# Kernel optimization log

Measured on AMD Instinct MI355X. Metric: run time of the kernel, lower is better.

## Reference

```python
"""Hybrid chunk-causal streaming-encoder trunk: DEPTH layers of
[adaLN-modulated RMSNorm -> three parallel token mixers (forgetting attention,
multi-head latent attention, stick-breaking attention) -> per-branch projection
to D_MODEL -> per-channel sigmoid-gated merge -> output projection -> gated residual]
followed by [adaLN-modulated RMSNorm -> SwiGLU FFN -> gated residual], then a final RMSNorm.

Inputs:  x (BATCH, SEQ, D_MODEL) float32, c (BATCH, D_MODEL) float32,
         positions (BATCH, SEQ) int32 absolute frame indices, plus per-layer weights.
Output:  (BATCH, SEQ, D_MODEL).
"""
import jax, jax.numpy as jnp
from jax import lax
import numpy as np

D_MODEL = 1024
BATCH = 8
SEQ = 4096
DEPTH = 2

CHUNK = 64
Q_BLOCK = 128
EPS = 1e-6
HEAD_DIM = 64
FOX_HEADS = 8
FOX_W = FOX_HEADS * HEAD_DIM
SB_HEADS = 8
SB_W = SB_HEADS * HEAD_DIM
MLA_HEADS = 8
MLA_Q_RANK = 384
MLA_KV_RANK = 256
MLA_NOPE = 64
MLA_ROPE = 32
MLA_V = 64
MLA_W = MLA_HEADS * MLA_V
ROPE_BASE = 10000.0
N_BRANCH = 3
D_FF = -(-8 * D_MODEL // (3 * 256)) * 256

SPLIT_WIDTHS = (3 * FOX_W, FOX_HEADS, MLA_Q_RANK, MLA_KV_RANK, MLA_ROPE, 3 * SB_W, N_BRANCH * D_MODEL)
IN_WIDTH = int(sum(SPLIT_WIDTHS))
SPLIT_POINTS = [int(p) for p in np.cumsum(SPLIT_WIDTHS)[:-1]]


def rms_norm(x, g):
    xf = x.astype(jnp.float32)
    y = xf * lax.rsqrt(jnp.mean(xf * xf, axis=-1, keepdims=True) + EPS)
    return (y * g.astype(jnp.float32)).astype(x.dtype)


def rope_tables(positions, dim):
    half = dim // 2
    inv = ROPE_BASE ** (-jnp.arange(half, dtype=jnp.float32) / half)
    ang = positions.astype(jnp.float32)[..., None] * inv
    return jnp.cos(ang), jnp.sin(ang)


def apply_rope(x, cos, sin):
    x1, x2 = jnp.split(x.astype(jnp.float32), 2, axis=-1)
    out = jnp.concatenate([x1 * cos - x2 * sin, x1 * sin + x2 * cos], axis=-1)
    return out.astype(x.dtype)


def to_heads(t, n_heads):
    b, s, w = t.shape
    return t.reshape(b, s, n_heads, w // n_heads).transpose(0, 2, 1, 3)


def merge_heads(t):
    b, h, s, d = t.shape
    return t.transpose(0, 2, 1, 3).reshape(b, s, h * d)


def to_blocks(t):
    b, h, s = t.shape[:3]
    t = t.reshape((b, h, s // Q_BLOCK, Q_BLOCK) + t.shape[3:])
    return jnp.moveaxis(t, 2, 0)


def from_blocks(t):
    nb, b, h, qb = t.shape[:4]
    return jnp.moveaxis(t, 0, 2).reshape((b, h, nb * qb) + t.shape[4:])


def fox_attention(q, k, v, log_f):
    s = q.shape[2]
    scale = q.shape[-1] ** -0.5
    cum = jnp.cumsum(log_f, axis=-1)
    kpos = jnp.arange(s)
    starts = jnp.arange(s // Q_BLOCK) * Q_BLOCK

    def block(args):
        qb, fq, start = args
        qpos = start + jnp.arange(Q_BLOCK)
        logits = jnp.einsum('bhqd,bhkd->bhqk', qb, k, preferred_element_type=jnp.float32) * scale
        logits = logits + fq[..., None] - cum[..., None, :]
        logits = jnp.where(kpos[None, :] <= qpos[:, None], logits, -jnp.inf)
        p = jax.nn.softmax(logits, axis=-1)
        return jnp.einsum('bhqk,bhkd->bhqd', p.astype(v.dtype), v)

    return from_blocks(lax.map(block, (to_blocks(q), to_blocks(cum), starts)))


def mla_attention(q_nope, q_rope, k_nope, k_rope, v):
    s = q_nope.shape[2]
    scale = (MLA_NOPE + MLA_ROPE) ** -0.5
    kchunk = jnp.arange(s) // CHUNK
    starts = jnp.arange(s // Q_BLOCK) * Q_BLOCK

    def block(args):
        qn, qr, start = args
        qchunk = (start + jnp.arange(Q_BLOCK)) // CHUNK
        logits = (jnp.einsum('bhqn,bhkn->bhqk', qn, k_nope, preferred_element_type=jnp.float32)
                  + jnp.einsum('bhqr,bkr->bhqk', qr, k_rope, preferred_element_type=jnp.float32)) * scale
        logits = jnp.where(kchunk[None, :] <= qchunk[:, None], logits, -jnp.inf)
        p = jax.nn.softmax(logits, axis=-1)
        return jnp.einsum('bhqk,bhkv->bhqv', p.astype(v.dtype), v)

    return from_blocks(lax.map(block, (to_blocks(q_nope), to_blocks(q_rope), starts)))


def stick_breaking_attention(q, k, v):
    s = q.shape[2]
    scale = q.shape[-1] ** -0.5
    kpos = jnp.arange(s)
    starts = jnp.arange(s // Q_BLOCK) * Q_BLOCK

    def block(args):
        qb, start = args
        qpos = start + jnp.arange(Q_BLOCK)
        mask = kpos[None, :] < qpos[:, None]
        z = jnp.einsum('bhqd,bhkd->bhqk', qb, k, preferred_element_type=jnp.float32) * scale
        log_beta = jax.nn.log_sigmoid(z)
        log_keep = jnp.where(mask, jax.nn.log_sigmoid(-z), 0.0)
        suffix = lax.cumsum(log_keep, axis=3, reverse=True) - log_keep
        a = jnp.where(mask, jnp.exp(log_beta + suffix), 0.0)
        return jnp.einsum('bhqk,bhkd->bhqd', a.astype(v.dtype), v)

    return from_blocks(lax.map(block, (to_blocks(q), starts)))


def setup_inputs(seed: int = 0) -> dict:
    key = jax.random.key(seed)
    ks = jax.random.split(key, 24)

    def nrm(k, shape, fan_in, gain=1.0):
        return jax.random.normal(k, shape, jnp.float32) * (gain * fan_in ** -0.5)

    def gain(k, shape):
        return 1.0 + 0.1 * jax.random.normal(k, shape, jnp.float32)

    x = jax.random.normal(ks[0], (BATCH, SEQ, D_MODEL), jnp.float32)
    c = jax.random.normal(ks[1], (BATCH, D_MODEL), jnp.float32)
    offs = jax.random.randint(ks[2], (BATCH, 1), 0, 10000, dtype=jnp.int32)
    positions = jnp.arange(SEQ, dtype=jnp.int32)[None, :] + offs
    return {
        "x": x,
        "c": c,
        "positions": positions,
        "g_mix": gain(ks[3], (DEPTH, D_MODEL)),
        "w_ada": nrm(ks[4], (DEPTH, D_MODEL, 6 * D_MODEL), D_MODEL, 0.5),
        "b_ada": 0.01 * jax.random.normal(ks[5], (DEPTH, 6 * D_MODEL), jnp.float32),
        "w_in": nrm(ks[6], (DEPTH, D_MODEL, IN_WIDTH), D_MODEL),
        "b_fox_f": jax.random.uniform(ks[7], (DEPTH, FOX_HEADS), jnp.float32, 1.0, 5.0),
        "g_mla_q": gain(ks[8], (DEPTH, MLA_Q_RANK)),
        "w_mla_uq": nrm(ks[9], (DEPTH, MLA_Q_RANK, MLA_HEADS * (MLA_NOPE + MLA_ROPE)), MLA_Q_RANK),
        "g_mla_kv": gain(ks[10], (DEPTH, MLA_KV_RANK)),
        "w_mla_ukv": nrm(ks[11], (DEPTH, MLA_KV_RANK, MLA_HEADS * (MLA_NOPE + MLA_V)), MLA_KV_RANK),
        "w_o_fox": nrm(ks[12], (DEPTH, FOX_W, D_MODEL), FOX_W),
        "w_o_mla": nrm(ks[13], (DEPTH, MLA_W, D_MODEL), MLA_W),
        "w_o_sb": nrm(ks[14], (DEPTH, SB_W, D_MODEL), SB_W),
        "w_out": nrm(ks[15], (DEPTH, D_MODEL, D_MODEL), D_MODEL),
        "g_ffn": gain(ks[16], (DEPTH, D_MODEL)),
        "w_ffn_gate": nrm(ks[17], (DEPTH, D_MODEL, D_FF), D_MODEL),
        "w_ffn_up": nrm(ks[18], (DEPTH, D_MODEL, D_FF), D_MODEL),
        "w_ffn_down": nrm(ks[19], (DEPTH, D_FF, D_MODEL), D_FF),
        "g_final": gain(ks[20], (D_MODEL,)),
    }


def reference(x, c, positions, g_mix, w_ada, b_ada, w_in, b_fox_f, g_mla_q, w_mla_uq, g_mla_kv,
              w_mla_ukv, w_o_fox, w_o_mla, w_o_sb, w_out, g_ffn, w_ffn_gate, w_ffn_up, w_ffn_down,
              g_final):
    b, s, d = x.shape
    cos, sin = rope_tables(positions, MLA_ROPE)
    cond = jax.nn.silu(c)
    for l in range(DEPTH):
        mod = (cond @ w_ada[l] + b_ada[l]).reshape(b, 6, d)
        sh_a, sc_a, gt_a, sh_f, sc_f, gt_f = [mod[:, i, None, :] for i in range(6)]

        u = rms_norm(x, g_mix[l]) * (1 + sc_a) + sh_a
        proj = u @ w_in[l]
        fox_qkv, fox_f, mla_ql, mla_kvl, mla_kr, sb_qkv, gate_logit = jnp.split(proj, SPLIT_POINTS, axis=-1)

        fq, fk, fv = [to_heads(t, FOX_HEADS) for t in jnp.split(fox_qkv, 3, axis=-1)]
        log_f = jax.nn.log_sigmoid((fox_f + b_fox_f[l]).astype(jnp.float32)).transpose(0, 2, 1)
        y_fox = merge_heads(fox_attention(fq, fk, fv, log_f))

        cq = rms_norm(mla_ql, g_mla_q[l])
        q = to_heads(cq @ w_mla_uq[l], MLA_HEADS)
        q_nope = q[..., :MLA_NOPE]
        q_rope = apply_rope(q[..., MLA_NOPE:], cos[:, None], sin[:, None])
        ckv = rms_norm(mla_kvl, g_mla_kv[l])
        kv = to_heads(ckv @ w_mla_ukv[l], MLA_HEADS)
        k_nope, mla_v = kv[..., :MLA_NOPE], kv[..., MLA_NOPE:]
        k_rope = apply_rope(mla_kr, cos, sin)
        y_mla = merge_heads(mla_attention(q_nope, q_rope, k_nope, k_rope, mla_v))

        sq, sk, sv = [to_heads(t, SB_HEADS) for t in jnp.split(sb_qkv, 3, axis=-1)]
        y_sb = merge_heads(stick_breaking_attention(sq, sk, sv))

        g = jax.nn.sigmoid(gate_logit.astype(jnp.float32)).astype(x.dtype).reshape(b, s, N_BRANCH, d)
        merged = (g[:, :, 0] * (y_fox @ w_o_fox[l])
                  + g[:, :, 1] * (y_mla @ w_o_mla[l])
                  + g[:, :, 2] * (y_sb @ w_o_sb[l]))
        x = x + gt_a * (merged @ w_out[l])

        u = rms_norm(x, g_ffn[l]) * (1 + sc_f) + sh_f
        h = jax.nn.silu(u @ w_ffn_gate[l]) * (u @ w_ffn_up[l])
        x = x + gt_f * (h @ w_ffn_down[l])
    return rms_norm(x, g_final)
```

## Files before the change

### kernel.hip

```cpp
#include <hip/hip_runtime.h>
#include <hip/hip_cooperative_groups.h>
#include <cstdint>
#include <cstdio>
namespace cg = cooperative_groups;

#ifndef MEGA
#define MEGA 1
#endif

typedef unsigned short bf16_t;
typedef short bf16x8 __attribute__((ext_vector_type(8)));
typedef float f32x16 __attribute__((ext_vector_type(16)));
typedef float f32x4 __attribute__((ext_vector_type(4)));
typedef unsigned u32x2 __attribute__((ext_vector_type(2)));
#define DI __device__ __forceinline__
typedef unsigned u32x4 __attribute__((ext_vector_type(4)));
#define GLOAD16(dst, ptr) asm volatile("global_load_dwordx4 %0, %1, off" : "=v"(dst) : "v"(ptr))
#define GLOAD4(dst, ptr)  asm volatile("global_load_dword %0, %1, off" : "=v"(dst) : "v"(ptr))
#define MFMA(a, b, c) __builtin_amdgcn_mfma_f32_32x32x16_bf16((a), (b), (c), 0, 0, 0)

namespace pg8 {
#define PG8_LAS __attribute__((address_space(3)))
typedef unsigned short bf16_t;
typedef short bf16x8 __attribute__((ext_vector_type(8)));
// ... 84 lines not shown
            if constexpr (SP2) {
            PG8_LDB(B0, 0, 0); PG8_LDB(B1, 0, 1); PG8_SCHED; PG8_LDA(At, 0, 0); PG8_STAGE(PG8_SA(1, 1), a1 + hstep, voffA);
            PG8_WAIT_V(8); PG8_WAIT_L(0); PG8_BAR; PG8_MMA(0, 0, At, B0); PG8_MMA(0, 1, At, B1); PG8_BAR; PG8_SCHED;
            PG8_LDA(At, 0, 1); PG8_STAGE(PG8_SB(0, 0), b2, voffB); PG8_STAGE(PG8_SB(0, 1), b2 + hstep, voffB); PG8_STAGE(PG8_SA(0, 0), a2, voffA);
            PG8_WAIT_V(8); PG8_WAIT_L(0); PG8_BAR; PG8_MMA(1, 0, At, B0); PG8_MMA(1, 1, At, B1); PG8_BAR; PG8_SCHED;
            PG8_LDB(B0, 1, 0); PG8_LDB(B1, 1, 1); PG8_SCHED; PG8_LDA(At, 1, 0); PG8_STAGE(PG8_SA(0, 1), a2 + hstep, voffA);
            PG8_WAIT_V(8); PG8_WAIT_L(0); PG8_BAR; PG8_MMA(0, 0, At, B0); PG8_MMA(0, 1, At, B1); PG8_BAR; PG8_SCHED;
            PG8_LDA(At, 1, 1); PG8_STAGE(PG8_SB(1, 0), b3, voffB); PG8_STAGE(PG8_SB(1, 1), b3 + hstep, voffB); PG8_STAGE(PG8_SA(1, 0), a3, voffA);
            PG8_WAIT_V(8); PG8_WAIT_L(0); PG8_BAR; PG8_MMA(1, 0, At, B0); PG8_MMA(1, 1, At, B1); PG8_BAR; PG8_SCHED;
            } else {
            PG8_LDB(B0, 0, 0); PG8_SCHED; PG8_LDA(At, 0, 0); PG8_STAGE(PG8_SA(1, 1), a1 + hstep, voffA);
            PG8_WAIT_L(8); PG8_BAR; PG8_WAIT_L(0); PG8_MMA(0, 0, At, B0); PG8_BAR; PG8_SCHED;
            PG8_LDB(B1, 0, 1); PG8_STAGE(PG8_SB(0, 0), b2, voffB);
            PG8_BAR; PG8_WAIT_L(0); PG8_MMA(0, 1, At, B1); PG8_BAR;
            PG8_LDA(At, 0, 1); PG8_STAGE(PG8_SA(0, 0), a2, voffA);
            PG8_BAR; PG8_WAIT_L(0); PG8_MMA(1, 0, At, B0); PG8_BAR; PG8_SCHED;
            PG8_STAGE(PG8_SB(0, 1), b2 + hstep, voffB);
            PG8_WAIT_V(6); PG8_BAR; PG8_MMA(1, 1, At, B1); PG8_BAR;
            PG8_LDB(B0, 1, 0); PG8_SCHED; PG8_LDA(At, 1, 0); PG8_STAGE(PG8_SA(0, 1), a2 + hstep, voffA);
            PG8_WAIT_L(8); PG8_BAR; PG8_WAIT_L(0); PG8_MMA(0, 0, At, B0); PG8_BAR; PG8_SCHED;
            PG8_LDB(B1, 1, 1); PG8_STAGE(PG8_SB(1, 0), b3, voffB);
            PG8_BAR; PG8_WAIT_L(0); PG8_MMA(0, 1, At, B1); PG8_BAR;
            PG8_LDA(At, 1, 1); PG8_STAGE(PG8_SA(1, 0), a3, voffA);
            PG8_BAR; PG8_WAIT_L(0); PG8_MMA(1, 0, At, B0); PG8_BAR; PG8_SCHED;
            PG8_STAGE(PG8_SB(1, 1), b3 + hstep, voffB);
            PG8_WAIT_V(6); PG8_BAR; PG8_MMA(1, 1, At, B1); PG8_BAR;
            }
        }
        if constexpr (ALIGN_EPI) { if (wr == 0) PG8_BAR; }
        if constexpr (!Epi::AFTER_DRAIN) { E(acc, cur, wr, wc, fr, fq); S.done(cur); }
        if (!has_next) break;
#pragma unroll
        for (int a = 0; a < 2; ++a)
#pragma unroll
            for (int b = 0; b < 2; ++b)
#pragma unroll
                for (int m = 0; m < 4; ++m)
#pragma unroll
                    for (int n = 0; n < 2; ++n) acc[a][b][m][n] = (f32x4){0.f, 0.f, 0.f, 0.f};
        cur = nxt; cA = nA; cB = nB; ++ui;
        if constexpr (ALIGN_EPI) { if (wr == 1) PG8_BAR; }
    }
    PG8_WAIT_V(0);
    if constexpr (!ALIGN_EPI) { if (wr == 0) PG8_BAR; }
    PG8_BAR;
    if constexpr (Epi::AFTER_DRAIN) { E.fused(acc, cur, wr, wc, fr, fq, lds, wid, lane); S.done(cur); }
#undef PG8_SA
#undef PG8_SB
#undef PG8_STAGE
#undef PG8_LDA
#undef PG8_LDB
#undef PG8_MMA
#undef PG8_WAIT_V
#undef PG8_WAIT_L
#undef PG8_BAR
#undef PG8_SCHED
}
}

constexpr int T_TOK = 32768;
constexpr int SEQ = 4096;
constexpr float LOG2E = 1.4426950408889634f;
constexpr float FOX_QS = 0.125f * 1.4426950408889634f;
constexpr float MLA_QS = 0.10206207261596575f * 1.4426950408889634f;
constexpr float EPS = 1e-6f;

constexpr size_t W_IN = 0, W_GATE = 4063232, W_UQ = 7208960, W_UKV = 7503872, W_OF = 7766016, W_OM = 8290304, W_OS = 8814592,
                 W_OUT = 9338880, W_FGU = 10387456, W_FD = 16154624, W_LAYER = 19038208;

constexpr int SMEM_BYTES = 2 * 74752 + 64 + 16;

struct Params {
    const float* x; const float* c; const int* pos;
    const float* g_mix; const float* w_ada; const float* b_ada; const float* w_in; const float* b_fox_f;
    const float* g_mla_q; const float* w_mla_uq; const float* g_mla_kv; const float* w_mla_ukv;
    const float* w_o_fox; const float* w_o_mla; const float* w_o_sb; const float* w_out;
    const float* g_ffn; const float* w_ffn_gate; const float* w_ffn_up; const float* w_ffn_down; const float* g_final;
    float* out;
    bf16_t* wt; float* mod; float* ropetab; float* logf; float* cum;
    bf16_t* u; bf16_t* qf; bf16_t* kf; bf16_t* vtf; bf16_t* qs; bf16_t* ks; bf16_t* vts;
    bf16_t* ql; bf16_t* kvl; bf16_t* kr; bf16_t* qn; bf16_t* qr; bf16_t* kn; bf16_t* vtm;
    bf16_t* merged; bf16_t* h;
    unsigned* bar; float* kmax;
};
typedef const __attribute__((address_space(4))) Params* KargPtr;
#if defined(__HIP_DEVICE_COMPILE__)
__device__ __forceinline__ KargPtr karg() { KargPtr pp = (KargPtr)__builtin_amdgcn_kernarg_segment_ptr(); asm volatile("" : "+s"(pp)); return pp; }
#else
__device__ __forceinline__ KargPtr karg() { return nullptr; }
#endif

__device__ const float ROPE_INV[16] = {1.0f, 0.5623413324356079f, 0.3162277638912201f, 0.17782793939113617f, 0.10000000149011612f, 0.05623413249850273f,
    0.03162277489900589f, 0.017782794311642647f, 0.009999999776482582f, 0.005623413249850273f, 0.003162277629598975f, 0.0017782794311642647f,
    0.0010000000474974513f, 0.000562341301701963f, 0.0003162277571391314f, 0.00017782794020604342f};

typedef __bf16 bf16x2_t __attribute__((ext_vector_type(2)));
typedef float f32x2_t __attribute__((ext_vector_type(2)));
DI unsigned pack_bf16(float lo, float hi) { const f32x2_t v = {lo, hi}; const bf16x2_t b = __builtin_convertvector(v, bf16x2_t); return __builtin_bit_cast(unsigned, b); }
DI bf16_t f2bf(float x) { return (bf16_t)(pack_bf16(x, 0.f) & 0xffffu); }
DI int vhalf() { return __builtin_amdgcn_readfirstlane((int)(threadIdx.x >> 8)); }
DI int tidx() { int t = threadIdx.x & 255; asm volatile("" : "+v"(t)); return t; }
DI int bidx() { int t = __builtin_amdgcn_readfirstlane((int)(blockIdx.x * 2 + (threadIdx.x >> 8))); asm volatile("" : "+s"(t)); return t; }
DI int gdim() { int t = gridDim.x * 2; asm volatile("" : "+s"(t)); return t; }
constexpr int VSMEM = 74752;
constexpr int FLAGS_OFF = 2 * VSMEM;
DI float fexp2(float x) { return __builtin_amdgcn_exp2f(x); }
DI float flog2(float x) { return __builtin_amdgcn_logf(x); }
DI float frcp(float x) { return __builtin_amdgcn_rcpf(x); }
DI float sigmoidf_(float x) { return frcp(1.0f + fexp2(-x * LOG2E)); }

DI bool next_tile(int it, int MT, int NT, int& mt, int& nt) {
    const int perx = gdim() >> 3, xcd = bidx() & 7, slot = bidx() >> 3;
    const long L = ((long)it * 8 + xcd) * perx + slot;
    if (L >= (long)MT * NT) return false;
    const int gsz = 8 * NT; const int grp = (int)(L / gsz), wi = (int)(L % gsz);
    mt = grp * 8 + (wi & 7); nt = wi >> 3; return true;
}

template <int BK>
DI void gemm_mainloop(const bf16_t* A, int lda, const bf16_t* B, int ldb, int K, f32x16 (&acc)[2][2], unsigned char* smem) {
    constexpr int CPR = BK / 8;
    constexpr int RPP = 256 / CPR;
    constexpr int NJ = 128 / RPP;
    constexpr int ROWB = BK * 2 + 16;
    constexpr int OPB = 128 * ROWB;
    constexpr int STB = 2 * OPB;
    constexpr int PASSB = RPP * ROWB;
    const int tid = tidx(), lane = tid & 63, w = tid >> 6, wm = w >> 1, wn = w & 1, r = lane & 31, hh = lane >> 5;
    const int lrow = tid / CPR, lcol = (tid % CPR) * 8;
    const bf16_t* ap = A + (size_t)lrow * lda + lcol;
    const bf16_t* bp = B + (size_t)lrow * ldb + lcol;
    const size_t astep = (size_t)RPP * lda, bstep = (size_t)RPP * ldb;
    const int st_off = lrow * ROWB + (tid % CPR) * 16;
    u32x4 ra0, ra1, ra2, ra3, rb0, rb1, rb2, rb3;
    ra0 = *(const u32x4*)(ap); rb0 = *(const u32x4*)(bp);
    ra1 = *(const u32x4*)(ap + astep); rb1 = *(const u32x4*)(bp + bstep);
    if constexpr (NJ == 4) { ra2 = *(const u32x4*)(ap + 2 * astep); rb2 = *(const u32x4*)(bp + 2 * bstep); ra3 = *(const u32x4*)(ap + 3 * astep); rb3 = *(const u32x4*)(bp + 3 * bstep); }
    else { ra2 = ra0; ra3 = ra0; rb2 = rb0; rb3 = rb0; }
#define GEMM_STAGE(D_) do { unsigned char* d_ = (D_); \
        *(u32x4*)(d_) = ra0; *(u32x4*)(d_ + OPB) = rb0; *(u32x4*)(d_ + PASSB) = ra1; *(u32x4*)(d_ + OPB + PASSB) = rb1; \
        if constexpr (NJ == 4) { *(u32x4*)(d_ + 2 * PASSB) = ra2; *(u32x4*)(d_ + OPB + 2 * PASSB) = rb2; *(u32x4*)(d_ + 3 * PASSB) = ra3; *(u32x4*)(d_ + OPB + 3 * PASSB) = rb3; } } while (0)
    GEMM_STAGE(smem + st_off);
    __syncthreads();
    const int nk = K / BK;
    const int rdA = (wm * 64 + r) * ROWB + hh * 16;
    const int rdB = OPB + (wn * 64 + r) * ROWB + hh * 16;
#define GEMM_FRAGS(KS_, A0_, A1_, B0_, B1_) do { \
        A0_ = *(const bf16x8*)(sa + (KS_) * 32); A1_ = *(const bf16x8*)(sa + 32 * ROWB + (KS_) * 32); \
        B0_ = *(const bf16x8*)(sb + (KS_) * 32); B1_ = *(const bf16x8*)(sb + 32 * ROWB + (KS_) * 32); } while (0)
#define GEMM_MFMA4(A0_, A1_, B0_, B1_) do { \
        acc[0][0] = MFMA(A0_, B0_, acc[0][0]); acc[0][1] = MFMA(A0_, B1_, acc[0][1]); \
        acc[1][0] = MFMA(A1_, B0_, acc[1][0]); acc[1][1] = MFMA(A1_, B1_, acc[1][1]); } while (0)
#define GEMM_COMPUTE(BUF_) do { \
        const unsigned char* sa = smem + (BUF_) * STB + rdA; \
        const unsigned char* sb = smem + (BUF_) * STB + rdB; \
        bf16x8 fa0, fa1, fb0, fb1, ga0, ga1, gb0, gb1; \
        GEMM_FRAGS(0, fa0, fa1, fb0, fb1); \
        GEMM_FRAGS(1, ga0, ga1, gb0, gb1); \
        __builtin_amdgcn_sched_barrier(0); \
        GEMM_MFMA4(fa0, fa1, fb0, fb1); \
        if constexpr (BK == 64) { \
            __builtin_amdgcn_sched_barrier(0); \
            GEMM_FRAGS(2, fa0, fa1, fb0, fb1); \
            __builtin_amdgcn_sched_barrier(0); \
            GEMM_MFMA4(ga0, ga1, gb0, gb1); \
            __builtin_amdgcn_sched_barrier(0); \
            GEMM_FRAGS(3, ga0, ga1, gb0, gb1); \
            __builtin_amdgcn_sched_barrier(0); \
            GEMM_MFMA4(fa0, fa1, fb0, fb1); \
        } \
        __builtin_amdgcn_sched_barrier(0); \
        GEMM_MFMA4(ga0, ga1, gb0, gb1); \
    } while (0)
    for (int kt = 0; kt < nk - 1; ++kt) {
// ... 243 lines not shown
    default: return n;
    }
}

DI void transpose_tile(const float* __restrict__ src, const float* __restrict__ src2, int ld, int K, bf16_t* __restrict__ dst, int map, const float* __restrict__ kscale, int n0, int k0, float* tile) {
    const int tid = tidx(), tx = tid & 63, ty = tid >> 6;
    const int sc = map_col(map, n0 + tx);
    if (map == 5 && (((n0 + tx) >> 4) & 1)) src = src2;
    const int scc = sc < 0 ? 0 : sc;
    const float* sp = src + (size_t)(k0 + ty) * ld + scc;
    float vals[16];
#pragma unroll
    for (int j = 0; j < 16; ++j) vals[j] = sp[(size_t)(4 * j) * ld];
    if (kscale) {
#pragma unroll
        for (int j = 0; j < 16; ++j) vals[j] *= kscale[k0 + ty + 4 * j];
    }
#pragma unroll
    for (int j = 0; j < 16; ++j) tile[(ty + 4 * j) * 65 + tx] = sc < 0 ? 0.f : vals[j];
    __syncthreads();
    const int n = tid >> 2, kq = (tid & 3) * 16;
    unsigned wv[8];
#pragma unroll
    for (int j = 0; j < 8; ++j) wv[j] = pack_bf16(tile[(kq + 2 * j) * 65 + n], tile[(kq + 2 * j + 1) * 65 + n]);
    uint4* d = (uint4*)(dst + (size_t)(n0 + n) * K + k0 + kq);
    d[0] = make_uint4(wv[0], wv[1], wv[2], wv[3]);
    d[1] = make_uint4(wv[4], wv[5], wv[6], wv[7]);
    __syncthreads();
}

DI void phase_prep(KargPtr p, unsigned char* smem) {
    const int tid = tidx();
    float* fs = (float*)smem;
    constexpr int NW = 9296, NMOD = 192, NROPE = 2048;
    for (int item = bidx(); item < NW + NMOD + NROPE; item += gdim()) {
        if (item < NW) {
            const int l = item / 4648; int ti = item % 4648;
            const float* src; const float* src2 = nullptr; int ld, K, Nd, map; size_t doff; const float* ksc = nullptr;
            if (ti < 992)       { src = p->w_in + (size_t)l * 1024 * 6824; ld = 6824; K = 1024; Nd = 3968; doff = W_IN; map = 1; }
            else if (ti < 1760) { ti -= 992;  src = p->w_in + (size_t)l * 1024 * 6824; ld = 6824; K = 1024; Nd = 3072; doff = W_GATE; map = 2; }
            else if (ti < 1832) { ti -= 1760; src = p->w_mla_uq + (size_t)l * 384 * 768; ld = 768; K = 384; Nd = 768; doff = W_UQ; map = 3; ksc = p->g_mla_q + l * 384; }
            else if (ti < 1896) { ti -= 1832; src = p->w_mla_ukv + (size_t)l * 256 * 1024; ld = 1024; K = 256; Nd = 1024; doff = W_UKV; map = 4; ksc = p->g_mla_kv + l * 256; }
            else if (ti < 2024) { ti -= 1896; src = p->w_o_fox + (size_t)l * 512 * 1024; ld = 1024; K = 512; Nd = 1024; doff = W_OF; map = 0; }
            else if (ti < 2152) { ti -= 2024; src = p->w_o_mla + (size_t)l * 512 * 1024; ld = 1024; K = 512; Nd = 1024; doff = W_OM; map = 0; }
            else if (ti < 2280) { ti -= 2152; src = p->w_o_sb + (size_t)l * 512 * 1024; ld = 1024; K = 512; Nd = 1024; doff = W_OS; map = 0; }
            else if (ti < 2536) { ti -= 2280; src = p->w_out + (size_t)l * 1024 * 1024; ld = 1024; K = 1024; Nd = 1024; doff = W_OUT; map = 0; }
            else if (ti < 3944) { ti -= 2536; src = p->w_ffn_gate + (size_t)l * 1024 * 2816; src2 = p->w_ffn_up + (size_t)l * 1024 * 2816; ld = 2816; K = 1024; Nd = 5632; doff = W_FGU; map = 5; }
            else                { ti -= 3944; src = p->w_ffn_down + (size_t)l * 2816 * 1024; ld = 1024; K = 2816; Nd = 1024; doff = W_FD; map = 0; }
            (void)Nd;
            const int kts = K >> 6; const int ntile = ti / kts, ktile = ti % kts;
            transpose_tile(src, src2, ld, K, p->wt + (size_t)l * W_LAYER + doff, map, ksc, ntile * 64, ktile * 64, fs);
        } else if (item < NW + NMOD) {
            const int mi = item - NW; const int l = mi / 96, c0 = (mi % 96) * 64;
            float* cond = fs;
            float* red = fs + 8192;
            for (int e = tid; e < 8192; e += 256) { const float cv = p->c[e]; cond[e] = cv * sigmoidf_(cv); }
            __syncthreads();
            const int tx = tid & 63, ty = tid >> 6;
            float a0 = 0, a1 = 0, a2 = 0, a3 = 0, a4 = 0, a5 = 0, a6 = 0, a7 = 0;
            const float* wsrc = p->w_ada + (size_t)l * 1024 * 6144 + c0 + tx;
#pragma unroll 8
            for (int k = ty * 256; k < ty * 256 + 256; ++k) {
                const float wv = wsrc[(size_t)k * 6144];
                a0 += cond[k] * wv; a1 += cond[1024 + k] * wv; a2 += cond[2048 + k] * wv; a3 += cond[3072 + k] * wv;
                a4 += cond[4096 + k] * wv; a5 += cond[5120 + k] * wv; a6 += cond[6144 + k] * wv; a7 += cond[7168 + k] * wv;
            }
            float* rr = red + ty * 512 + tx;
            rr[0] = a0; rr[64] = a1; rr[128] = a2; rr[192] = a3; rr[256] = a4; rr[320] = a5; rr[384] = a6; rr[448] = a7;
            __syncthreads();
            for (int o = tid; o < 512; o += 256) {
                const int b = o >> 6, xx = o & 63;
                const float s = red[o] + red[512 + o] + red[1024 + o] + red[1536 + o] + p->b_ada[l * 6144 + c0 + xx];
                p->mod[(size_t)(l * 8 + b) * 6144 + c0 + xx] = s;
            }
            __syncthreads();
        } else {
            const int e = (item - NW - NMOD) * 256 + tid;
            const int i = e & 15, tok = e >> 4;
            const float ang = (float)p->pos[tok] * ROPE_INV[i];
            const double a = (double)ang;
            const double kq = rint(a * 0.63661977236758134308);
            const double rr = fma(-kq, 1.57079632679489661923, a);
            const double r2 = rr * rr;
            const double sn = rr * (1.0 + r2 * (-1.0 / 6 + r2 * (1.0 / 120 + r2 * (-1.0 / 5040 + r2 * (1.0 / 362880 + r2 * (-1.0 / 39916800))))));
            const double cs = 1.0 + r2 * (-0.5 + r2 * (1.0 / 24 + r2 * (-1.0 / 720 + r2 * (1.0 / 40320 + r2 * (-1.0 / 3628800 + r2 * (1.0 / 479001600))))));
            const int q = ((int)(long long)kq) & 3;
            const double co = (q == 0) ? cs : (q == 1) ? -sn : (q == 2) ? -cs : sn;
            const double si = (q == 0) ? sn : (q == 1) ? cs : (q == 2) ? -sn : -cs;
            p->ropetab[2 * (size_t)e] = (float)co; p->ropetab[2 * (size_t)e + 1] = (float)si;
        }
    }
}

DI float wave_sum(float v) {
#pragma unroll
    for (int o = 32; o >= 1; o >>= 1) v += __shfl_xor(v, o);
    return v;
}
DI void phase_norm(const float* __restrict__ xin, const float* __restrict__ g, const float* __restrict__ modl, int sh_idx, int sc_idx, bf16_t* __restrict__ uout) {
    const int lane = tidx() & 63, w = tidx() >> 6;
    for (int row = bidx() * 4 + w; row < T_TOK; row += gdim() * 4) {
        const int b = row >> 12;
        const f32x4* xr = (const f32x4*)(xin + (size_t)row * 1024);
        f32x4 v[4]; float ss = 0.f;
#pragma unroll
        for (int j = 0; j < 4; ++j) { v[j] = xr[lane + 64 * j]; ss += v[j][0] * v[j][0] + v[j][1] * v[j][1] + v[j][2] * v[j][2] + v[j][3] * v[j][3]; }
        ss = wave_sum(ss);
        const float rstd = rsqrtf(ss * (1.0f / 1024.0f) + EPS);
        const float* mb = modl + (size_t)b * 6144;
#pragma unroll
        for (int j = 0; j < 4; ++j) {
            const int col = 4 * (lane + 64 * j);
            const f32x4 g4 = *(const f32x4*)(g + col), sc4 = *(const f32x4*)(mb + sc_idx * 1024 + col), sh4 = *(const f32x4*)(mb + sh_idx * 1024 + col);
            float y[4];
#pragma unroll
            for (int e = 0; e < 4; ++e) y[e] = (v[j][e] * rstd) * g4[e] * (1.0f + sc4[e]) + sh4[e];
            u32x2 pk; pk.x = pack_bf16(y[0], y[1]); pk.y = pack_bf16(y[2], y[3]);
            *(u32x2*)(uout + (size_t)row * 1024 + col) = pk;
        }
    }
}
DI void phase_final(KargPtr p) {
    const int lane = tidx() & 63, w = tidx() >> 6;
    for (int row = bidx() * 4 + w; row < T_TOK; row += gdim() * 4) {
        f32x4* xr = (f32x4*)(p->out + (size_t)row * 1024);
        f32x4 v[4]; float ss = 0.f;
#pragma unroll
        for (int j = 0; j < 4; ++j) { v[j] = xr[lane + 64 * j]; ss += v[j][0] * v[j][0] + v[j][1] * v[j][1] + v[j][2] * v[j][2] + v[j][3] * v[j][3]; }
        ss = wave_sum(ss);
        const float rstd = rsqrtf(ss * (1.0f / 1024.0f) + EPS);
#pragma unroll
        for (int j = 0; j < 4; ++j) {
            const f32x4 g4 = *(const f32x4*)(p->g_final + 4 * (lane + 64 * j));
            f32x4 o;
#pragma unroll
            for (int e = 0; e < 4; ++e) o[e] = (v[j][e] * rstd) * g4[e];
            xr[lane + 64 * j] = o;
        }
    }
}

struct EpiInprojA {
    static constexpr bool PERM = false, AFTER_DRAIN = false;
    bf16_t* qf; bf16_t* kf; bf16_t* qs; bf16_t* ks; bf16_t* ql; bf16_t* kvl; bf16_t* kr; float* logf; const float* ropetab; const float* bfox;
    __device__ __forceinline__ void operator()(const pg8::f32x4 (&acc)[2][2][4][2], const pg8::Unit& u, int wr, int wc, int fr, int fq) const {
        const int row0 = u.pm * 256 + wr * 64 + fr;
        const int cw = wc * 32 + fq * 4;
#pragma unroll
        for (int bj = 0; bj < 2; ++bj) {
            bf16_t* dst; int ld; float sc = 1.0f; bool special = false;
            if (u.pn < 8) { const int region = u.pn >> 1; dst = (region == 0 ? qf : region == 1 ? kf : region == 2 ? qs : ks) + (u.pn & 1) * 256 + bj * 128; ld = 512; if (region == 0 || region == 2) sc = FOX_QS; }
            else if (u.pn == 8) { dst = ql + bj * 128; ld = 384; }
            else if (u.pn == 9) { if (bj == 0) { dst = ql + 256; ld = 384; } else { dst = kvl; ld = 256; } }
            else { dst = kvl + 128; ld = 256; special = (bj == 1); }
            if (!special) {
#pragma unroll
                for (int ai = 0; ai < 2; ++ai)
#pragma unroll
                    for (int m = 0; m < 4; ++m) {
                        bf16_t* rowp = dst + (size_t)(row0 + ai * 128 + m * 16) * ld + cw;
#pragma unroll
                        for (int n = 0; n < 2; ++n) { const pg8::f32x4 v = acc[ai][bj][m][n] * sc; u32x2 pk; pk.x = pack_bf16(v[0], v[1]); pk.y = pack_bf16(v[2], v[3]); *(u32x2*)(rowp + n * 16) = pk; }
                    }
            } else if (wc == 0) {
#pragma unroll
                for (int ai = 0; ai < 2; ++ai)
#pragma unroll
                    for (int m = 0; m < 4; ++m) {
// ... 398 lines not shown
                    const float base = run + (hh == 0 ? Gp : 0.f);
                    const float e3 = base, e2 = e3 + lk0[4 * g + 3], e1 = e2 + lk0[4 * g + 2], e0 = e1 + lk0[4 * g + 1];
                    s0[4 * g + 3] = fexp2(s0[4 * g + 3] + e3); s0[4 * g + 2] = fexp2(s0[4 * g + 2] + e2);
                    s0[4 * g + 1] = fexp2(s0[4 * g + 1] + e1); s0[4 * g] = fexp2(s0[4 * g] + e0);
                    run += G + Gp;
                }
                carry = run;
            }
#pragma unroll
            for (int s2 = 0; s2 < 2; ++s2) {
                unsigned pk0[4], pk1[4];
#pragma unroll
                for (int j = 0; j < 4; ++j) { pk0[j] = pack_bf16(s0[8 * s2 + 2 * j], s0[8 * s2 + 2 * j + 1]); pk1[j] = pack_bf16(s1[8 * s2 + 2 * j], s1[8 * s2 + 2 * j + 1]); }
                const uint4 u0 = make_uint4(pk0[0], pk0[1], pk0[2], pk0[3]), u1 = make_uint4(pk1[0], pk1[1], pk1[2], pk1[3]);
                const bf16x8 pf0 = __builtin_bit_cast(bf16x8, u0), pf1 = __builtin_bit_cast(bf16x8, u1);
                const bf16x8 v00 = *(const bf16x8*)(vb + r * VROWB + (16 * s2 + 8 * hh) * 2);
                const bf16x8 v01 = *(const bf16x8*)(vb + (32 + r) * VROWB + (16 * s2 + 8 * hh) * 2);
                const bf16x8 v10 = *(const bf16x8*)(vb + r * VROWB + (32 + 16 * s2 + 8 * hh) * 2);
                const bf16x8 v11 = *(const bf16x8*)(vb + (32 + r) * VROWB + (32 + 16 * s2 + 8 * hh) * 2);
                o0 = MFMA(v00, pf0, o0); o1 = MFMA(v01, pf0, o1);
                o0 = MFMA(v10, pf1, o0); o1 = MFMA(v11, pf1, o1);
            }
        }
    };
#define SB_FLAGS(N_) do { if (TYPE != 1) { if (TYPE == 2) wdone = (__all(carry < -170.f) != 0); if (lane == 0) flags[((N_) & 1) * 8 + w8] = wdone ? 1u : 0u; } } while (0)
#define SB_DONE(N_) (TYPE != 1 && ((flags[((N_) & 1) * 8] & flags[((N_) & 1) * 8 + 1] & flags[((N_) & 1) * 8 + 2] & flags[((N_) & 1) * 8 + 3] & flags[((N_) & 1) * 8 + 4] & flags[((N_) & 1) * 8 + 5] & flags[((N_) & 1) * 8 + 6] & flags[((N_) & 1) * 8 + 7]) != 0u))
    __syncthreads();
    if (TYPE != 1 && tid < 16) flags[tid] = 0;
    LOAD_TILE(A, TILE_OF(0));
    WAIT_ALL(A);
    STORE_TILE(A, 0);
    LOAD_TILE(A, TILE_OF(1));
    __syncthreads();
    for (int n = 0; n < ntiles; n += 2) {
        LOAD_TILE(B, TILE_OF(n + 2));
        __builtin_amdgcn_sched_barrier(0);
        compute(TILE_OF(n), 0);
        __builtin_amdgcn_sched_barrier(0);
        WAIT_OLD(A);
        STORE_TILE(A, 1);
        SB_FLAGS(n);
        __syncthreads();
        if (SB_DONE(n)) break;
        if (n + 1 >= ntiles) break;
        LOAD_TILE(A, TILE_OF(n + 3));
        __builtin_amdgcn_sched_barrier(0);
        compute(TILE_OF(n + 1), 1);
        __builtin_amdgcn_sched_barrier(0);
        WAIT_OLD(B);
        STORE_TILE(B, 0);
        SB_FLAGS(n + 1);
        __syncthreads();
        if (SB_DONE(n + 1)) break;
    }
    asm volatile("s_waitcnt vmcnt(0)" : "+v"(rk0A), "+v"(rk1A), "+v"(rv0A), "+v"(rv1A), "+v"(rkrA), "+v"(rckA), "+v"(rk0B), "+v"(rk1B), "+v"(rv0B), "+v"(rv1B), "+v"(rkrB), "+v"(rckB));
    float inv = 1.0f;
    if (TYPE != 2) { const float lt = lsum + __shfl_xor(lsum, 32); inv = frcp(lt); }
    bf16_t* yg = (TYPE == 0 ? p->qf : TYPE == 1 ? p->qn : p->qs) + tokq * 512 + h * 64;
#pragma unroll
    for (int g = 0; g < 4; ++g) {
        u32x2 a, c2;
        a.x = pack_bf16(o0[4 * g] * inv, o0[4 * g + 1] * inv); a.y = pack_bf16(o0[4 * g + 2] * inv, o0[4 * g + 3] * inv);
        c2.x = pack_bf16(o1[4 * g] * inv, o1[4 * g + 1] * inv); c2.y = pack_bf16(o1[4 * g + 2] * inv, o1[4 * g + 3] * inv);
        *(u32x2*)(yg + 8 * g + 4 * hh) = a;
        *(u32x2*)(yg + 32 + 8 * g + 4 * hh) = c2;
    }
}

DI void phase_attn(KargPtr p, unsigned char* smem) {
    for (int idx = bidx(); idx < 6144; idx += gdim()) {
        if (idx < 4096) {
            const int j = idx >> 9, g = (idx >> 7) & 3, rem = idx & 127, bh = ((rem & 63) + 13 * j) & 63;
            const int qb = 31 - 4 * j - ((j & 1) ? 3 - g : g);
            const int type = ((rem >> 6) + j) & 1;
            if (type == 0) attn_item<0>(p, bh >> 3, bh & 7, qb, smem);
            else attn_item<1>(p, bh >> 3, bh & 7, qb, smem);
        } else {
            const int j = idx - 4096; const int qb = 31 - (j >> 6), bh = j & 63;
            attn_item<2>(p, bh >> 3, bh & 7, qb, smem);
        }
    }
}

DI void phase_merge(KargPtr p, int l, unsigned char* smem) {
    const bf16_t* WL = p->wt + (size_t)l * W_LAYER;
    unsigned* park = (unsigned*)(smem + 40960) + tidx();
    for (int it = 0;; ++it) {
        int mt, nt; if (!next_tile(it, 256, 8, mt, nt)) break;
        const int m0 = mt * 128;
        f32x16 mer[2][2]; zero_acc(mer);
#pragma unroll 1
        for (int br = 0; br < 3; ++br) {
            f32x16 acc[2][2]; zero_acc(acc);
            gemm_mainloop<32>(WL + W_GATE + (size_t)(br * 1024 + nt * 128) * 1024, 1024, p->u + (size_t)m0 * 1024, 1024, 1024, acc, smem);
#pragma unroll
            for (int a = 0; a < 2; ++a)
#pragma unroll
                for (int c = 0; c < 2; ++c)
#pragma unroll
                    for (int j = 0; j < 8; ++j) park[((a * 2 + c) * 8 + j) * 256] = pack_bf16(sigmoidf_(acc[a][c][2 * j]), sigmoidf_(acc[a][c][2 * j + 1]));
            zero_acc(acc);
            const bf16_t* Y = (br == 0 ? p->qf : br == 1 ? p->qn : p->qs) + (size_t)m0 * 512;
            const bf16_t* WO = WL + (br == 0 ? W_OF : br == 1 ? W_OM : W_OS) + (size_t)nt * 128 * 512;
            gemm_mainloop<32>(WO, 512, Y, 512, 512, acc, smem);
#pragma unroll
            for (int a = 0; a < 2; ++a)
#pragma unroll
                for (int c = 0; c < 2; ++c)
#pragma unroll
                    for (int j = 0; j < 8; ++j) {
                        const unsigned gv = park[((a * 2 + c) * 8 + j) * 256];
                        const float g0 = __uint_as_float(gv << 16), g1 = __uint_as_float(gv & 0xffff0000u);
                        mer[a][c][2 * j] += g0 * acc[a][c][2 * j]; mer[a][c][2 * j + 1] += g1 * acc[a][c][2 * j + 1];
                    }
        }
        stage_store_128(mer, p->merged + (size_t)m0 * 1024 + nt * 128, 1024, smem);
    }
}

DI void phase_outproj(KargPtr p, int l, unsigned char* smem_phys) {
    EpiResidual E; E.xin = (l == 0) ? p->x : p->out; E.xout = p->out; E.modl = p->mod + (size_t)l * 8 * 6144; E.gidx = 2;
    big_gemm(p->merged, p->wt + (size_t)l * W_LAYER + W_OUT, 1024, 1024, E, smem_phys);
}
DI void phase_ffn_up(KargPtr p, int l, unsigned char* smem_phys) {
    EpiFfnUp E; E.h = p->h;
    big_gemm(p->u, p->wt + (size_t)l * W_LAYER + W_FGU, 5632, 1024, E, smem_phys);
}
DI void phase_ffn_down(KargPtr p, int l, unsigned char* smem_phys) {
    EpiResidual E; E.xin = p->out; E.xout = p->out; E.modl = p->mod + (size_t)l * 8 * 6144; E.gidx = 5;
    big_gemm(p->h, p->wt + (size_t)l * W_LAYER + W_FD, 1024, 2816, E, smem_phys);
}

DI void run_phase(int ph, int l, unsigned char* smem_phys) {
#ifdef ONLY_PH
    if (ph != ONLY_PH) return;
#endif
    KargPtr p = karg();
    unsigned char* smem = smem_phys + vhalf() * VSMEM;
    switch (ph) {
    case 0: phase_prep(p, smem); break;
    case 1: phase_norm((l == 0) ? p->x : p->out, p->g_mix + l * 1024, p->mod + (size_t)l * 8 * 6144, 0, 1, p->u); break;
    case 2: phase_inproj(p, l, smem_phys); break;
    case 3: phase_mla_up(p, l, smem); break;
    case 4: phase_attn(p, smem); break;
    case 5: phase_merge(p, l, smem); break;
    case 6: phase_outproj(p, l, smem_phys); break;
    case 7: phase_norm(p->out, p->g_ffn + l * 1024, p->mod + (size_t)l * 8 * 6144, 3, 4, p->u); break;
    case 8: phase_ffn_up(p, l, smem_phys); break;
    case 9: phase_ffn_down(p, l, smem_phys); break;
    default: phase_final(p); break;
    }
}

#define XB_TMO      128
#define XB_XCNT(j)  (256  + 64 * (j))
#define XB_XSUB(j)  (1280 + 64 * (j))
#define XB_XGEN(j)  (2304 + 64 * (j))
#define XB_TOP      3328
#define XB_TOPGEN   3392
#define XCD_BAR_WORDS 3456
#define XB_SPIN_CAP (1u << 20)
#define LAS __attribute__((address_space(3)))
DI unsigned xb_ld(unsigned* p)              { return __hip_atomic_load(p, __ATOMIC_RELAXED, __HIP_MEMORY_SCOPE_AGENT); }
DI unsigned xb_add(unsigned* p, unsigned v) { return __hip_atomic_fetch_add(p, v, __ATOMIC_RELAXED, __HIP_MEMORY_SCOPE_AGENT); }
DI unsigned xb_xcc_id() { return (unsigned)__builtin_amdgcn_s_getreg((3 << 11) | 20) & 0xFu; }
#define XB_SPIN(cond, bar) do { unsigned _sp = 0; while (cond) { __builtin_amdgcn_s_sleep(1); \
    if ((++_sp & 255u) == 0u) { if (xb_ld(&(bar)[XB_TMO])) break; if (_sp > XB_SPIN_CAP) { atomicAdd(&(bar)[XB_TMO], 1u); break; } } } } while (0)
struct XcdBarrier { unsigned* bar; unsigned x; volatile LAS unsigned* st; };
DI XcdBarrier xcd_barrier_post(unsigned* bar, volatile LAS unsigned* st) {
    XcdBarrier b; b.bar = bar; b.x = xb_xcc_id(); b.st = st;
    if (threadIdx.x == 0) (void)xb_add(&bar[XB_XCNT(b.x)], 1u);
    return b;
}
DI void xcd_barrier_complete(unsigned* bar, unsigned x, unsigned& nloc, unsigned& nx) {
    const unsigned G = gridDim.x * gridDim.y * gridDim.z;
    unsigned sum, cnt, mine, sp = 0u;
    for (;;) {
        sum = 0u; cnt = 0u; mine = 0u;
#pragma unroll
        for (unsigned j = 0; j < 16; ++j) { const unsigned c = xb_ld(&bar[XB_XCNT(j)]); sum += c; cnt += (c > 0u) ? 1u : 0u; mine = (j == x) ? c : mine; }
        if (sum == G) break;
        __builtin_amdgcn_s_sleep(1);
        if ((++sp & 255u) == 0u) { if (xb_ld(&bar[XB_TMO])) break; if (sp > XB_SPIN_CAP) { atomicAdd(&bar[XB_TMO], 1u); break; } }
    }
    nloc = mine > 0u ? mine : 1u; nx = cnt > 0u ? cnt : 1u;
}
DI void xcd_barrier(const XcdBarrier& b) {
    asm volatile("s_waitcnt vmcnt(0)" ::: "memory");
    __syncthreads();
    if (threadIdx.x == 0) {
        unsigned* bar = b.bar;
        __builtin_amdgcn_s_waitcnt(0);
        unsigned nloc = b.st[0], nx = b.st[1];
        if (nloc == 0u) { xcd_barrier_complete(bar, b.x, nloc, nx); b.st[0] = nloc; b.st[1] = nx; }
        const unsigned old = xb_add(&bar[XB_XSUB(b.x)], 1u);
        const unsigned gen = old / nloc;
        if (old + 1u == (gen + 1u) * nloc) {
            __builtin_amdgcn_fence(__ATOMIC_RELEASE, "agent");
            asm volatile("s_waitcnt vmcnt(0)" ::: "memory");
            const unsigned og = xb_add(&bar[XB_TOP], 1u);
            const unsigned tg = og / nx;
            if (og + 1u == (tg + 1u) * nx) xb_add(&bar[XB_TOPGEN], 1u);
            else XB_SPIN(xb_ld(&bar[XB_TOPGEN]) == tg, bar);
            __builtin_amdgcn_fence(__ATOMIC_ACQUIRE, "agent");
            xb_add(&bar[XB_XGEN(b.x)], 1u);
            asm volatile("s_waitcnt vmcnt(0)" ::: "memory");
        } else {
            XB_SPIN(xb_ld(&bar[XB_XGEN(b.x)]) == gen, bar);
            __builtin_amdgcn_fence(__ATOMIC_ACQUIRE, "agent");
            asm volatile("s_waitcnt vmcnt(0)" ::: "memory");
        }
    }
    __syncthreads();
}

#if MEGA
__global__ void __launch_bounds__(512, 2) __attribute__((amdgpu_waves_per_eu(2, 2))) mega_kernel(Params p) {
    extern __shared__ __attribute__((aligned(16))) unsigned char smem[];
    cg::grid_group grid = cg::this_grid();
    volatile LAS unsigned* st = (volatile LAS unsigned*)(smem + SMEM_BYTES - 16);
    if (threadIdx.x == 0) { st[0] = 0u; st[1] = 0u; }
    __syncthreads();
    const XcdBarrier xb = xcd_barrier_post(karg()->bar, st);
    run_phase(0, 0, smem);
    grid.sync();
#pragma unroll 1
    for (int l = 0; l < 2; ++l) {
#pragma unroll 1
        for (int ph = 1; ph <= 9; ++ph) {
            run_phase(ph, l, smem); xcd_barrier(xb);
#ifdef DBL_PH
            if (ph == DBL_PH) { run_phase(ph, l, smem); xcd_barrier(xb); }
#endif
        }
    }
    run_phase(10, 0, smem);
}
#else
__global__ void __launch_bounds__(512, 2) __attribute__((amdgpu_waves_per_eu(2, 2))) phase_kernel(Params p, int ph, int l) {
    extern __shared__ __attribute__((aligned(16))) unsigned char smem[];
    run_phase(ph, l, smem);
}
#endif

extern "C" void kernel_launch(void* const* d_in, const int* in_sizes, int n_in, void* d_out, int out_size, void* d_ws, size_t ws_size, hipStream_t stream) {
    (void)in_sizes; (void)n_in; (void)out_size;
    Params p{};
    p.x = (const float*)d_in[0]; p.c = (const float*)d_in[1]; p.pos = (const int*)d_in[2];
    p.g_mix = (const float*)d_in[3]; p.w_ada = (const float*)d_in[4]; p.b_ada = (const float*)d_in[5]; p.w_in = (const float*)d_in[6]; p.b_fox_f = (const float*)d_in[7];
    p.g_mla_q = (const float*)d_in[8]; p.w_mla_uq = (const float*)d_in[9]; p.g_mla_kv = (const float*)d_in[10]; p.w_mla_ukv = (const float*)d_in[11];
    p.w_o_fox = (const float*)d_in[12]; p.w_o_mla = (const float*)d_in[13]; p.w_o_sb = (const float*)d_in[14]; p.w_out = (const float*)d_in[15];
    p.g_ffn = (const float*)d_in[16]; p.w_ffn_gate = (const float*)d_in[17]; p.w_ffn_up = (const float*)d_in[18]; p.w_ffn_down = (const float*)d_in[19]; p.g_final = (const float*)d_in[20];
    p.out = (float*)d_out;
    unsigned char* ws = (unsigned char*)d_ws; size_t off = 0;
    auto take = [&](size_t bytes) { unsigned char* q = ws + off; off += (bytes + 255) & ~(size_t)255; return q; };
    p.bar = (unsigned*)take(16384);
    p.kmax = (float*)take(256);
    p.wt = (bf16_t*)take(2 * W_LAYER * 2);
    p.mod = (float*)take(2 * 8 * 6144 * 4);
    p.ropetab = (float*)take((size_t)T_TOK * 16 * 2 * 4);
    p.logf = (float*)take((size_t)64 * SEQ * 4);
    p.cum = (float*)take((size_t)64 * SEQ * 4);
    p.u = (bf16_t*)take((size_t)T_TOK * 1024 * 2);
    p.qf = (bf16_t*)take((size_t)T_TOK * 512 * 2);
    p.kf = (bf16_t*)take((size_t)T_TOK * 512 * 2);
    p.vtf = (bf16_t*)take((size_t)T_TOK * 512 * 2);
    p.qs = (bf16_t*)take((size_t)T_TOK * 512 * 2);
    p.ks = (bf16_t*)take((size_t)T_TOK * 512 * 2);
    p.vts = (bf16_t*)take((size_t)T_TOK * 512 * 2);
    p.ql = (bf16_t*)take((size_t)T_TOK * 384 * 2);
    p.kvl = (bf16_t*)take((size_t)T_TOK * 256 * 2);
    p.kr = (bf16_t*)take((size_t)T_TOK * 32 * 2);
    p.qn = (bf16_t*)take((size_t)T_TOK * 512 * 2);
    p.qr = (bf16_t*)take((size_t)T_TOK * 256 * 2);
    p.kn = (bf16_t*)take((size_t)T_TOK * 512 * 2);
    p.vtm = (bf16_t*)take((size_t)T_TOK * 512 * 2);
    p.merged = p.kf;
    p.h = p.qf;
    if (off > ws_size) { fprintf(stderr, "kernel_launch: workspace too small: need %zu, have %zu\n", off, ws_size); return; }

#if MEGA
    static int grid_blocks = 0;
    if (!grid_blocks) {
        int dev = 0, cus = 0, per_cu = 0;
        (void)hipGetDevice(&dev);
        (void)hipDeviceGetAttribute(&cus, hipDeviceAttributeMultiprocessorCount, dev);
        (void)hipFuncSetAttribute((const void*)mega_kernel, hipFuncAttributeMaxDynamicSharedMemorySize, SMEM_BYTES);
        (void)hipOccupancyMaxActiveBlocksPerMultiprocessor(&per_cu, (const void*)mega_kernel, 512, SMEM_BYTES);
        per_cu = 1;
        grid_blocks = cus * per_cu;
        grid_blocks &= ~7;
    }
    (void)hipMemsetAsync(p.bar, 0, 16384, stream);
    void* args[] = {&p};
    hipError_t e = hipLaunchCooperativeKernel((const void*)mega_kernel, dim3(grid_blocks), dim3(512), args, SMEM_BYTES, stream);
    if (e != hipSuccess) fprintf(stderr, "cooperative launch failed: %s (grid %d)\n", hipGetErrorString(e), grid_blocks);
#else
    static bool attr = false;
    if (!attr) { (void)hipFuncSetAttribute((const void*)phase_kernel, hipFuncAttributeMaxDynamicSharedMemorySize, SMEM_BYTES); attr = true; }
    const int G = 512;
    hipLaunchKernelGGL(phase_kernel, dim3(G), dim3(256), SMEM_BYTES, stream, p, 0, 0);
    for (int l = 0; l < 2; ++l)
        for (int ph = 1; ph <= 9; ++ph) hipLaunchKernelGGL(phase_kernel, dim3(G), dim3(256), SMEM_BYTES, stream, p, ph, l);
    hipLaunchKernelGGL(phase_kernel, dim3(G), dim3(256), SMEM_BYTES, stream, p, 10, 0);
#endif
}
```

Measured before the change: 5.047 ms.

## Split gate GEMM into separate big-GEMM phase storing sigmoid gates to workspace

Moves the sigmoid gate GEMM (u @ w_gate, 3072 wide) out of the merge phase into its own phase that runs through the optimized big_gemm path. That phase writes bf16 sigmoid gates into reused workspace buffers, and it adds an extra grid barrier. The merge phase now reads these gates from global memory instead of recomputing them per tile via LDS parking, and its output-projection mainloop uses a larger K-step. Workspace buffers are reordered so the gate buffers alias dead attention scratch. This trades an extra 3×T×1024 bf16 write/read and a barrier for a more efficient GEMM. RoPE polynomial coefficients also move into a device array.

```diff
diff --git a/kernel.hip b/kernel.hip
--- a/kernel.hip
+++ b/kernel.hip
@@ -190,6 +190,7 @@
     bf16_t* ql; bf16_t* kvl; bf16_t* kr; bf16_t* qn; bf16_t* qr; bf16_t* kn; bf16_t* vtm;
     bf16_t* merged; bf16_t* h;
     unsigned* bar; float* kmax;
+    bf16_t* gs0; bf16_t* gs1; bf16_t* gs2;
 };
 typedef const __attribute__((address_space(4))) Params* KargPtr;
 #if defined(__HIP_DEVICE_COMPILE__)
@@ -198,6 +199,8 @@
 __device__ __forceinline__ KargPtr karg() { return nullptr; }
 #endif
 
+__device__ double ROPE_POLY[11] = {-1.0 / 6, 1.0 / 120, -1.0 / 5040, 1.0 / 362880, -1.0 / 39916800,
+    -0.5, 1.0 / 24, -1.0 / 720, 1.0 / 40320, -1.0 / 3628800, 1.0 / 479001600};
 __device__ const float ROPE_INV[16] = {1.0f, 0.5623413324356079f, 0.3162277638912201f, 0.17782793939113617f, 0.10000000149011612f, 0.05623413249850273f,
     0.03162277489900589f, 0.017782794311642647f, 0.009999999776482582f, 0.005623413249850273f, 0.003162277629598975f, 0.0017782794311642647f,
     0.0010000000474974513f, 0.000562341301701963f, 0.0003162277571391314f, 0.00017782794020604342f};
@@ -607,8 +610,9 @@
             const double kq = rint(a * 0.63661977236758134308);
             const double rr = fma(-kq, 1.57079632679489661923, a);
             const double r2 = rr * rr;
-            const double sn = rr * (1.0 + r2 * (-1.0 / 6 + r2 * (1.0 / 120 + r2 * (-1.0 / 5040 + r2 * (1.0 / 362880 + r2 * (-1.0 / 39916800))))));
-            const double cs = 1.0 + r2 * (-0.5 + r2 * (1.0 / 24 + r2 * (-1.0 / 720 + r2 * (1.0 / 40320 + r2 * (-1.0 / 3628800 + r2 * (1.0 / 479001600))))));
+            const double* C = ROPE_POLY;
+            const double sn = rr * (1.0 + r2 * (C[0] + r2 * (C[1] + r2 * (C[2] + r2 * (C[3] + r2 * C[4])))));
+            const double cs = 1.0 + r2 * (C[5] + r2 * (C[6] + r2 * (C[7] + r2 * (C[8] + r2 * (C[9] + r2 * C[10])))));
             const int q = ((int)(long long)kq) & 3;
             const double co = (q == 0) ? cs : (q == 1) ? -sn : (q == 2) ? -cs : sn;
             const double si = (q == 0) ? sn : (q == 1) ? cs : (q == 2) ? -sn : -cs;
@@ -1173,9 +1177,32 @@
     }
 }
 
+struct EpiGate {
+    static constexpr bool PERM = false, AFTER_DRAIN = false;
+    bf16_t* gs0; bf16_t* gs1;
+    __device__ __forceinline__ void operator()(const pg8::f32x4 (&acc)[2][2][4][2], const pg8::Unit& u, int wr, int wc, int fr, int fq) const {
+        const int br = u.pn >> 2;
+        bf16_t* dst = (br == 0 ? gs0 : gs1 + (size_t)(br - 1) * T_TOK * 1024) + (u.pn & 3) * 256 + wc * 32 + fq * 4;
+        const int row0 = u.pm * 256 + wr * 64 + fr;
+#pragma unroll
+        for (int ai = 0; ai < 2; ++ai)
+#pragma unroll
+            for (int m = 0; m < 4; ++m) {
+                bf16_t* rowp = dst + (size_t)(row0 + ai * 128 + m * 16) * 1024;
+#pragma unroll
+                for (int bj = 0; bj < 2; ++bj)
+#pragma unroll
+                    for (int n = 0; n < 2; ++n) { const pg8::f32x4 v = acc[ai][bj][m][n]; u32x2 pk; pk.x = pack_bf16(sigmoidf_(v[0]), sigmoidf_(v[1])); pk.y = pack_bf16(sigmoidf_(v[2]), sigmoidf_(v[3])); *(u32x2*)(rowp + bj * 128 + n * 16) = pk; }
+            }
+    }
+};
+DI void phase_gate(KargPtr p, int l, unsigned char* smem_phys) {
+    EpiGate E; E.gs0 = p->gs0; E.gs1 = p->gs1;
+    big_gemm<EpiGate, false>(p->u, p->wt + (size_t)l * W_LAYER + W_GATE, 3072, 1024, E, smem_phys);
+}
 DI void phase_merge(KargPtr p, int l, unsigned char* smem) {
+    const int tid = tidx(), lane = tid & 63, w = tid >> 6, wm = w >> 1, wn = w & 1, r = lane & 31, hh = lane >> 5;
     const bf16_t* WL = p->wt + (size_t)l * W_LAYER;
-    unsigned* park = (unsigned*)(smem + 40960) + tidx();
     for (int it = 0;; ++it) {
         int mt, nt; if (!next_tile(it, 256, 8, mt, nt)) break;
         const int m0 = mt * 128;
@@ -1183,26 +1210,28 @@
 #pragma unroll 1
         for (int br = 0; br < 3; ++br) {
             f32x16 acc[2][2]; zero_acc(acc);
-            gemm_mainloop<32>(WL + W_GATE + (size_t)(br * 1024 + nt * 128) * 1024, 1024, p->u + (size_t)m0 * 1024, 1024, 1024, acc, smem);
-#pragma unroll
-            for (int a = 0; a < 2; ++a)
-#pragma unroll
-                for (int c = 0; c < 2; ++c)
-#pragma unroll
-                    for (int j = 0; j < 8; ++j) park[((a * 2 + c) * 8 + j) * 256] = pack_bf16(sigmoidf_(acc[a][c][2 * j]), sigmoidf_(acc[a][c][2 * j + 1]));
-            zero_acc(acc);
             const bf16_t* Y = (br == 0 ? p->qf : br == 1 ? p->qn : p->qs) + (size_t)m0 * 512;
             const bf16_t* WO = WL + (br == 0 ? W_OF : br == 1 ? W_OM : W_OS) + (size_t)nt * 128 * 512;
-            gemm_mainloop<32>(WO, 512, Y, 512, 512, acc, smem);
+            gemm_mainloop<64>(WO, 512, Y, 512, 512, acc, smem);
+            const bf16_t* G = (br == 0 ? p->gs0 : p->gs1 + (size_t)(br - 1) * T_TOK * 1024) + (size_t)(m0 + wn * 64 + r) * 1024 + nt * 128 + wm * 64 + 4 * hh;
+            u32x2 gv[2][2][4];
 #pragma unroll
             for (int a = 0; a < 2; ++a)
 #pragma unroll
                 for (int c = 0; c < 2; ++c)
 #pragma unroll
-                    for (int j = 0; j < 8; ++j) {
-                        const unsigned gv = park[((a * 2 + c) * 8 + j) * 256];
-                        const float g0 = __uint_as_float(gv << 16), g1 = __uint_as_float(gv & 0xffff0000u);
-                        mer[a][c][2 * j] += g0 * acc[a][c][2 * j]; mer[a][c][2 * j + 1] += g1 * acc[a][c][2 * j + 1];
+                    for (int g = 0; g < 4; ++g) gv[a][c][g] = *(const u32x2*)(G + (size_t)c * 32 * 1024 + a * 32 + 8 * g);
+#pragma unroll
+            for (int a = 0; a < 2; ++a)
+#pragma unroll
+                for (int c = 0; c < 2; ++c)
+#pragma unroll
+                    for (int g = 0; g < 4; ++g) {
+                        const unsigned x0 = gv[a][c][g].x, x1 = gv[a][c][g].y;
+                        mer[a][c][4 * g]     += __uint_as_float(x0 << 16) * acc[a][c][4 * g];
+                        mer[a][c][4 * g + 1] += __uint_as_float(x0 & 0xffff0000u) * acc[a][c][4 * g + 1];
+                        mer[a][c][4 * g + 2] += __uint_as_float(x1 << 16) * acc[a][c][4 * g + 2];
+                        mer[a][c][4 * g + 3] += __uint_as_float(x1 & 0xffff0000u) * acc[a][c][4 * g + 3];
                     }
         }
         stage_store_128(mer, p->merged + (size_t)m0 * 1024 + nt * 128, 1024, smem);
@@ -1235,6 +1264,7 @@
     case 3: phase_mla_up(p, l, smem); break;
     case 4: phase_attn(p, smem); break;
     case 5: phase_merge(p, l, smem); break;
+    case 12: phase_gate(p, l, smem_phys); break;
     case 6: phase_outproj(p, l, smem_phys); break;
     case 7: phase_norm(p->out, p->g_ffn + l * 1024, p->mod + (size_t)l * 8 * 6144, 3, 4, p->u); break;
     case 8: phase_ffn_up(p, l, smem_phys); break;
@@ -1319,6 +1349,7 @@
     for (int l = 0; l < 2; ++l) {
 #pragma unroll 1
         for (int ph = 1; ph <= 9; ++ph) {
+            if (ph == 5) { run_phase(12, l, smem); xcd_barrier(xb); }
             run_phase(ph, l, smem); xcd_barrier(xb);
 #ifdef DBL_PH
             if (ph == DBL_PH) { run_phase(ph, l, smem); xcd_barrier(xb); }
@@ -1359,13 +1390,17 @@
     p.qs = (bf16_t*)take((size_t)T_TOK * 512 * 2);
     p.ks = (bf16_t*)take((size_t)T_TOK * 512 * 2);
     p.vts = (bf16_t*)take((size_t)T_TOK * 512 * 2);
+    p.qn = (bf16_t*)take((size_t)T_TOK * 512 * 2);
     p.ql = (bf16_t*)take((size_t)T_TOK * 384 * 2);
     p.kvl = (bf16_t*)take((size_t)T_TOK * 256 * 2);
     p.kr = (bf16_t*)take((size_t)T_TOK * 32 * 2);
-    p.qn = (bf16_t*)take((size_t)T_TOK * 512 * 2);
     p.qr = (bf16_t*)take((size_t)T_TOK * 256 * 2);
     p.kn = (bf16_t*)take((size_t)T_TOK * 512 * 2);
     p.vtm = (bf16_t*)take((size_t)T_TOK * 512 * 2);
+    (void)take((size_t)8 << 20);
+    p.gs0 = p.ks;
+    p.gs1 = p.ql;
+    p.gs2 = p.ql + (size_t)T_TOK * 1024;
     p.merged = p.kf;
     p.h = p.qf;
     if (off > ws_size) { fprintf(stderr, "kernel_launch: workspace too small: need %zu, have %zu\n", off, ws_size); return; }
```

Result: faster. 4.761 ms (-5.7%).
